# Kernel tuning notes

Hardware: AMD Instinct MI355X
Metric: run time of the kernel (lower is better)

The kernel has to match this reference:

```python
"""Hybrid decoder layer with Hymba-style parallel head groups (causal).

Per layer:
  h = x + W_out( concat[ GLA(head group A), dilated sliding-window attention(head group B) ] )
        where both groups read one RMSNorm(x) through one combined input projection
  h = h + memory cross-attention( RMSNorm(h), RMSNorm(mem) )
  h = h + gated conv-FFN( RMSNorm(h) )
after DEPTH layers: final RMSNorm.

Inputs : x (BATCH, SEQ, D_MODEL), mem (BATCH, MEM_LEN, D_MODEL), per-layer weights stacked
         on a leading DEPTH axis, one T5 relative-bias table rel_bias (REL_BUCKETS, DIL_HEADS)
         shared by all layers.
Output : (BATCH, SEQ, D_MODEL)
"""
import math, functools
import jax, jax.numpy as jnp
from jax import lax
import numpy as np

D_MODEL = 4096
BATCH = 4
SEQ = 4096
DEPTH = 1

MEM_LEN = 256
RMS_EPS = 1e-6
GLA_HEADS = 4
GLA_DV = D_MODEL // 2 // GLA_HEADS
GLA_DK = GLA_DV // 2
GLA_LOWRANK = 16
GLA_TAU = 16.0
GLA_CHUNK = 64
DIL_HEAD_DIM = 128
DIL_HEADS = D_MODEL // 2 // DIL_HEAD_DIM
DIL_CONFIGS = ((128, 1), (512, 4), (2048, 16))
REL_BUCKETS = 32
REL_MAX_DIST = 2048
XATTN_HEADS = 4
XATTN_HEAD_DIM = 128
XATTN_WIDTH = XATTN_HEADS * XATTN_HEAD_DIM
D_FF = ((8 * D_MODEL // 3 + 255) // 256) * 256
CONV_WIDTH = 3
MIX_WIDTH = GLA_HEADS * GLA_DV + DIL_HEADS * DIL_HEAD_DIM
NEG_INF = -1e30


def _proj_sizes():
    return (GLA_HEADS * GLA_DK,
            GLA_HEADS * GLA_DK,
            GLA_HEADS * GLA_DV,
            GLA_LOWRANK,
            GLA_HEADS * GLA_DV,
            DIL_HEADS * DIL_HEAD_DIM,
            DIL_HEADS * DIL_HEAD_DIM,
            DIL_HEADS * DIL_HEAD_DIM)


def rmsnorm(x, g):
    xf = x.astype(jnp.float32)
    y = xf * lax.rsqrt(jnp.mean(xf * xf, axis=-1, keepdims=True) + RMS_EPS)
    return (y * g.astype(jnp.float32)).astype(x.dtype)


def t5_bucket(dist):
    max_exact = REL_BUCKETS // 2
    d_f = jnp.maximum(dist, 1).astype(jnp.float32)
    large = max_exact + (jnp.log(d_f / max_exact) / math.log(REL_MAX_DIST / max_exact)
                         * (REL_BUCKETS - max_exact)).astype(jnp.int32)
    large = jnp.minimum(large, REL_BUCKETS - 1)
    return jnp.where(dist < max_exact, dist, large)


def gla_chunked(q, k, v, g_log):
    """Causal GLA: S_t = diag(a_t) S_{t-1} + k_t^T v_t, o_t = q_t S_t.
    q, k, g_log: (B, S, H, DK) float32 (g_log = log a_t <= 0); v: (B, S, H, DV).
    Returns (B, S, H, DV)."""
    B, S, H, DK = q.shape
    DV = v.shape[-1]
    C = GLA_CHUNK
    N = S // C

    def chunk(t):
        return t.reshape(B, N, C, H, -1).transpose(1, 0, 3, 2, 4)

    q, k, v, g = map(chunk, (q * DK ** -0.5, k, v, g_log))
    b = jnp.cumsum(g, axis=3)
    b_last = b[:, :, :, -1:, :]
    b_mid = b[:, :, :, C // 2:C // 2 + 1, :]
    q_start = q * jnp.exp(b)
    k_end = k * jnp.exp(b_last - b)
    chunk_decay = jnp.exp(b_last[:, :, :, 0, :])

    def step(state, inp):
        q_c, k_c, v_c, dec = inp
        o_c = jnp.einsum('bhcd,bhde->bhce', q_c, state)
        state = state * dec[..., None] + jnp.einsum('bhcd,bhce->bhde', k_c, v_c)
        return state, o_c

    state0 = jnp.zeros((B, H, DK, DV), jnp.float32)
    _, o_inter = lax.scan(step, state0, (q_start, k_end, v, chunk_decay))

    att = jnp.einsum('nbhcd,nbhjd->nbhcj', q * jnp.exp(b - b_mid), k * jnp.exp(b_mid - b))
    att = jnp.where(jnp.tril(jnp.ones((C, C), bool)), att, 0.0)
    o = o_inter + jnp.einsum('nbhcj,nbhje->nbhce', att, v)
    return o.transpose(1, 0, 3, 2, 4).reshape(B, S, H, DV)


def dilated_branch(q, k, v, dilation, steps, rel_bias):
    """One (window, dilation) configuration: each query attends to itself and the
    positions at distances d, 2d, ..., steps*d behind it. Keys are gathered by stride
    (reshape into residue classes mod d) and swept in banded blocks of `steps` queries.
    q, k, v: (B, S, H, E). Returns unnormalised output (B,S,H,E) f32, row max and
    softmax denominator (B,S,H) f32."""
    B, S, H, E = q.shape
    L = S // dilation
    nb = -(-L // steps)
    Lp = nb * steps

    def to_blocks(t):
        t = t.reshape(B, L, dilation, H, E)
        t = jnp.pad(t, ((0, 0), (0, Lp - L), (0, 0), (0, 0), (0, 0)))
        return t.reshape(B, nb, steps, dilation, H, E)

    def with_prev(t):
        prev = jnp.pad(t, ((0, 0), (1, 0), (0, 0), (0, 0), (0, 0), (0, 0)))[:, :-1]
        return jnp.concatenate([prev, t], axis=2)

    qb, kb, vb = to_blocks(q), to_blocks(k), to_blocks(v)
    kw, vw = with_prev(kb), with_prev(vb)
    logits = jnp.einsum('bnqrhe,bnkrhe->bnrhqk', qb, kw,
                        preferred_element_type=jnp.float32) * (E ** -0.5)

    qi = jnp.arange(steps)[:, None]
    kj = jnp.arange(2 * steps)[None, :]
    rel = qi + steps - kj
    band = (rel >= 0) & (rel <= steps)
    key_exists = (jnp.arange(nb)[:, None, None] * steps + kj[None] - steps) >= 0
    valid = band[None] & key_exists
    bias = rel_bias[t5_bucket(jnp.clip(rel, 0, steps) * dilation)].astype(jnp.float32)
    logits = logits + jnp.transpose(bias, (2, 0, 1))[None, None, None]
    logits = jnp.where(valid[None, :, None, None], logits, NEG_INF)

    m = jnp.max(logits, axis=-1)
    p = jnp.exp(logits - m[..., None])
    s = jnp.sum(p, axis=-1)
    o = jnp.einsum('bnrhqk,bnkrhe->bnqrhe', p.astype(v.dtype), vw,
                   preferred_element_type=jnp.float32)

    o = o.reshape(B, Lp, dilation, H, E)[:, :L].reshape(B, S, H, E)
    m = jnp.transpose(m, (0, 1, 4, 2, 3)).reshape(B, Lp, dilation, H)[:, :L].reshape(B, S, H)
    s = jnp.transpose(s, (0, 1, 4, 2, 3)).reshape(B, Lp, dilation, H)[:, :L].reshape(B, S, H)
    return o, m, s


def dilated_attention(q, k, v, rel_bias):
    outs = [dilated_branch(q, k, v, d, w // d, rel_bias) for (w, d) in DIL_CONFIGS]
    m_max = functools.reduce(jnp.maximum, [m for _, m, _ in outs])
    num = jnp.zeros(q.shape, jnp.float32)
    den = jnp.zeros(q.shape[:-1], jnp.float32)
    for o, m, s in outs:
        wgt = jnp.exp(m - m_max)
        num = num + wgt[..., None] * o
        den = den + wgt * s
    return num / den[..., None]


def memory_cross_attention(hn, memn, w_q, w_k, w_v, w_o):
    B, S, _ = hn.shape
    M = memn.shape[1]
    q = (hn @ w_q).reshape(B, S, XATTN_HEADS, XATTN_HEAD_DIM)
    k = (memn @ w_k).reshape(B, M, XATTN_HEADS, XATTN_HEAD_DIM)
    v = (memn @ w_v).reshape(B, M, XATTN_HEADS, XATTN_HEAD_DIM)
    logits = jnp.einsum('bshe,bmhe->bhsm', q, k,
                        preferred_element_type=jnp.float32) * (XATTN_HEAD_DIM ** -0.5)
    p = jax.nn.softmax(logits, axis=-1)
    o = jnp.einsum('bhsm,bmhe->bshe', p.astype(v.dtype), v).reshape(B, S, XATTN_WIDTH)
    return o @ w_o


def causal_dwconv(u, w, b):
    K = w.shape[0]
    S = u.shape[1]
    up = jnp.pad(u, ((0, 0), (K - 1, 0), (0, 0)))
    y = b
    for i in range(K):
        y = y + up[:, i:i + S] * w[i]
    return y


def hybrid_layer(x, mem, rel_bias, norm_mix_g, w_in, gla_w_gate2, gla_b_gate, gla_norm_g,
                 w_out, norm_xattn_g, mem_norm_g, w_xq, w_xk, w_xv, w_xo, norm_ffn_g,
                 w_ffn_gate, w_ffn_up, ffn_conv_w, ffn_conv_b, w_ffn_down):
    B, S, _ = x.shape
    f32 = jnp.float32

    hn = rmsnorm(x, norm_mix_g)
    proj = hn @ w_in
    split_at = np.cumsum(_proj_sizes())[:-1].tolist()
    gq, gk, gv, glr, gr, dq, dk, dv = jnp.split(proj, split_at, axis=-1)

    g_log = jax.nn.log_sigmoid((glr @ gla_w_gate2 + gla_b_gate).astype(f32)) / GLA_TAU
    o_gla = gla_chunked(gq.reshape(B, S, GLA_HEADS, GLA_DK).astype(f32),
                        gk.reshape(B, S, GLA_HEADS, GLA_DK).astype(f32),
                        gv.reshape(B, S, GLA_HEADS, GLA_DV).astype(f32),
                        g_log.reshape(B, S, GLA_HEADS, GLA_DK))
    o_gla = rmsnorm(o_gla, gla_norm_g) * jax.nn.silu(
        gr.astype(f32)).reshape(B, S, GLA_HEADS, GLA_DV)
    o_gla = o_gla.reshape(B, S, GLA_HEADS * GLA_DV)

    o_dil = dilated_attention(dq.reshape(B, S, DIL_HEADS, DIL_HEAD_DIM),
                              dk.reshape(B, S, DIL_HEADS, DIL_HEAD_DIM),
                              dv.reshape(B, S, DIL_HEADS, DIL_HEAD_DIM), rel_bias)
    o_dil = o_dil.reshape(B, S, DIL_HEADS * DIL_HEAD_DIM)

    mix = jnp.concatenate([o_gla, o_dil], axis=-1).astype(x.dtype) @ w_out
    h = x + mix

    h = h + memory_cross_attention(rmsnorm(h, norm_xattn_g), rmsnorm(mem, mem_norm_g),
                                   w_xq, w_xk, w_xv, w_xo)

    hn = rmsnorm(h, norm_ffn_g)
    gate = causal_dwconv(hn @ w_ffn_gate, ffn_conv_w, ffn_conv_b)
    h = h + (jax.nn.silu(gate) * (hn @ w_ffn_up)) @ w_ffn_down
    return h


def setup_inputs(seed: int = 0) -> dict:
    key = jax.random.key(seed)
    ks = jax.random.split(key, 22)
    f32 = jnp.float32

    def nrm(k, shape, scale):
        return jax.random.normal(k, shape, f32) * scale

    def gain(k, shape):
        return 1.0 + 0.05 * jax.random.normal(k, shape, f32)

    L = DEPTH
    n_cols = sum(_proj_sizes())
    return {
        'x': nrm(ks[0], (BATCH, SEQ, D_MODEL), 1.0),
        'mem': nrm(ks[1], (BATCH, MEM_LEN, D_MODEL), 1.0),
        'rel_bias': nrm(ks[2], (REL_BUCKETS, DIL_HEADS), 0.5),
        'norm_mix_g': gain(ks[3], (L, D_MODEL)),
        'w_in': nrm(ks[4], (L, D_MODEL, n_cols), D_MODEL ** -0.5),
        'gla_w_gate2': nrm(ks[5], (L, GLA_LOWRANK, GLA_HEADS * GLA_DK), GLA_LOWRANK ** -0.5),
        'gla_b_gate': nrm(ks[6], (L, GLA_HEADS * GLA_DK), 0.1),
        'gla_norm_g': gain(ks[7], (L, GLA_DV)),
        'w_out': nrm(ks[8], (L, MIX_WIDTH, D_MODEL), MIX_WIDTH ** -0.5),
        'norm_xattn_g': gain(ks[9], (L, D_MODEL)),
        'mem_norm_g': gain(ks[10], (L, D_MODEL)),
        'w_xq': nrm(ks[11], (L, D_MODEL, XATTN_WIDTH), D_MODEL ** -0.5),
        'w_xk': nrm(ks[12], (L, D_MODEL, XATTN_WIDTH), D_MODEL ** -0.5),
        'w_xv': nrm(ks[13], (L, D_MODEL, XATTN_WIDTH), D_MODEL ** -0.5),
        'w_xo': nrm(ks[14], (L, XATTN_WIDTH, D_MODEL), XATTN_WIDTH ** -0.5),
        'norm_ffn_g': gain(ks[15], (L, D_MODEL)),
        'w_ffn_gate': nrm(ks[16], (L, D_MODEL, D_FF), D_MODEL ** -0.5),
        'w_ffn_up': nrm(ks[17], (L, D_MODEL, D_FF), D_MODEL ** -0.5),
        'ffn_conv_w': nrm(ks[18], (L, CONV_WIDTH, D_FF), CONV_WIDTH ** -0.5),
        'ffn_conv_b': nrm(ks[19], (L, D_FF), 0.02),
        'w_ffn_down': nrm(ks[20], (L, D_FF, D_MODEL), D_FF ** -0.5),
        'final_norm_g': gain(ks[21], (D_MODEL,)),
    }


def reference(x, mem, rel_bias, norm_mix_g, w_in, gla_w_gate2, gla_b_gate, gla_norm_g,
              w_out, norm_xattn_g, mem_norm_g, w_xq, w_xk, w_xv, w_xo, norm_ffn_g,
              w_ffn_gate, w_ffn_up, ffn_conv_w, ffn_conv_b, w_ffn_down, final_norm_g):
    h = x
    for i in range(DEPTH):
        h = hybrid_layer(h, mem, rel_bias, norm_mix_g[i], w_in[i], gla_w_gate2[i],
                         gla_b_gate[i], gla_norm_g[i], w_out[i], norm_xattn_g[i],
                         mem_norm_g[i], w_xq[i], w_xk[i], w_xv[i], w_xo[i], norm_ffn_g[i],
                         w_ffn_gate[i], w_ffn_up[i], ffn_conv_w[i], ffn_conv_b[i],
                         w_ffn_down[i])
    return rmsnorm(h, final_norm_g)
```

## Files before the change

### kernel.hip

```cpp
#include <hip/hip_runtime.h>
#include <hip/hip_bf16.h>
#include <cstdio>
#include <cstdint>
#include <cmath>
#include <type_traits>
#ifndef MK_N_LAUNCHES
#define MK_N_LAUNCHES 1
#endif
namespace pg8 {
#define PG8_LAS __attribute__((address_space(3)))
typedef unsigned short bf16_t;
typedef short bf16x8 __attribute__((ext_vector_type(8)));
typedef float f32x4 __attribute__((ext_vector_type(4)));
typedef unsigned u32x4 __attribute__((ext_vector_type(4)));
constexpr int BM = 256, BK = 64, HALF = 128, HTB = HALF * BK * 2  , STAGE_BYTES = 8 * HTB, NXCD = 8, WGM = 8;

__host__ __device__ __forceinline__ int lds_byte(int r, int c) { const int st = (r >> 4) * 2 + (c >> 5), rr = r & 15, cc = c & 31, ob = rr * 64 + cc * 2; return st * 1024 + (ob ^ (((ob >> 9) & 1) << 5)); }
__host__ __device__ __forceinline__ void stage_rc(int b, int& R, int& C) { const int st = b / 1024, sb = b % 1024, swz = sb ^ (((sb >> 9) & 1) << 5); R = (st >> 1) * 16 + swz / 64; C = (st & 1) * 32 + (swz % 64) / 2; }
__host__ __device__ __forceinline__ int perm32(int rho) { const int n = rho >> 4, i = rho & 15; return 8 * (i >> 2) + 4 * n + (i & 3); }

struct Unit { int pm, pn; };
struct Gemm { const bf16_t* A; const bf16_t* Bt; int M, N, K; };

struct StaticOrder {
    int nM, nN, nwg, G, c;
    __host__ __device__ void init(int M, int N, int G_, int c_) { nM = M / BM; nN = N / BM; nwg = nM * nN; G = G_; c = c_; }
    __host__ __device__ bool next(int i, Unit& u) const {
        const long L = (long)i * G + c; if (L >= nwg) return false;
        int wgid = (int)L; { const int q = nwg / NXCD, r = nwg % NXCD, xcd = wgid % NXCD, off = wgid / NXCD; wgid = (xcd < r ? xcd * (q + 1) : r * (q + 1) + (xcd - r) * q) + off; }
        const int nig = WGM * nN, gid = wgid / nig, fm = gid * WGM, gsz = (nM - fm) < WGM ? (nM - fm) : WGM;
        u.pm = fm + ((wgid % nig) % gsz); u.pn = (wgid % nig) / gsz; return true;
    }
    __device__ __forceinline__ void a_ready(const Unit&) const {}
    __device__ __forceinline__ void done(const Unit&) const {}
};

__device__ __forceinline__ unsigned cvt_pk_bf16(float lo, float hi) { unsigned r; asm volatile("v_cvt_pk_bf16_f32 %0, %1, %2" : "=v"(r) : "v"(lo), "v"(hi)); return r; }
typedef float f32x2 __attribute__((ext_vector_type(2)));
typedef unsigned u32x2 __attribute__((ext_vector_type(2)));
typedef int i32x4 __attribute__((ext_vector_type(4)));
constexpr float RMS_EPS = 1e-6f;
constexpr float SS_SCALE = 1048576.0f;
__device__ __forceinline__ float rstd_of(const unsigned long long* ss, int row, float inv_n) { return 1.0f / sqrtf((float)ss[row] * (inv_n / SS_SCALE) + RMS_EPS); }

struct Seg { bf16_t* base; int ld; int col0; int pad; };
struct EpiProj {
    static constexpr bool PERM = true, AFTER_DRAIN = false, PREFETCH = false, I8 = false; typedef f32x4 AccT;
    bf16_t *gq, *gk, *gv, *gr, *dqkv;
    __device__ __forceinline__ void operator()(const f32x4 (&acc)[2][2][4][2], const Unit& u, int wr, int wc, int fr, int fq) const {
        const int colt = u.pn * BM; const int row0 = u.pm * BM + wr * 64 + fr;
        if (colt < 6144) {
            bf16_t* base; int ld, c0;
            if (colt < 1024) { base = gq; ld = 1024; c0 = colt; } else if (colt < 2048) { base = gk; ld = 1024; c0 = colt - 1024; }
            else if (colt < 4096) { base = gv; ld = 2048; c0 = colt - 2048; } else { base = gr; ld = 2048; c0 = colt - 4096; }
            const int col0 = c0 + wc * 32 + 8 * fq;
#pragma unroll
            for (int ai = 0; ai < 2; ++ai)
#pragma unroll
                for (int m = 0; m < 4; ++m) { bf16_t* rowp = base + (size_t)(row0 + ai * HALF + m * 16) * ld + col0;
#pragma unroll
                    for (int bj = 0; bj < 2; ++bj) { const f32x4 v0 = acc[ai][bj][m][0], v1 = acc[ai][bj][m][1];
                        u32x4 w; w.x = cvt_pk_bf16(v0[0], v0[1]); w.y = cvt_pk_bf16(v0[2], v0[3]); w.z = cvt_pk_bf16(v1[0], v1[1]); w.w = cvt_pk_bf16(v1[2], v1[3]);
                        __builtin_nontemporal_store(w, (u32x4*)(rowp + bj * HALF)); } }
        } else {
            const int c = colt - 6144, ten = c >> 11, h0 = (c & 2047) >> 7;
            bf16_t* base = dqkv + (size_t)ten * ((size_t)16384 * 2048) + wc * 32 + 8 * fq;
#pragma unroll
            for (int ai = 0; ai < 2; ++ai)
#pragma unroll
                for (int m = 0; m < 4; ++m) { const int row = row0 + ai * HALF + m * 16, b = row >> 12, sq = row & 4095;
#pragma unroll
                    for (int bj = 0; bj < 2; ++bj) { const f32x4 v0 = acc[ai][bj][m][0], v1 = acc[ai][bj][m][1];
                        u32x4 w; w.x = cvt_pk_bf16(v0[0], v0[1]); w.y = cvt_pk_bf16(v0[2], v0[3]); w.z = cvt_pk_bf16(v1[0], v1[1]); w.w = cvt_pk_bf16(v1[2], v1[3]);
                        __builtin_nontemporal_store(w, (u32x4*)(base + ((size_t)((b * 16 + h0 + bj) * 4096 + sq)) * 128)); } }
        }
    }
};
struct EpiProjQ {
    static constexpr bool PERM = true, AFTER_DRAIN = false, PREFETCH = false, I8 = true; typedef i32x4 AccT;
    bf16_t* dqkv; const float* rsc; const unsigned* cmax;
    __device__ __forceinline__ void operator()(const i32x4 (&acc)[2][2][4][2], const Unit& u, int wr, int wc, int fr, int fq) const {
        const int c = u.pn * BM, ten = c >> 11, h0 = (c & 2047) >> 7; const int row0 = u.pm * BM + wr * 64 + fr;
        bf16_t* base = dqkv + (size_t)ten * ((size_t)16384 * 2048) + wc * 32 + 8 * fq;
        float cs[2][8];
#pragma unroll
        for (int bj = 0; bj < 2; ++bj) { const u32x4 m0 = *(const u32x4*)(cmax + c + bj * HALF + wc * 32 + 8 * fq), m1 = *(const u32x4*)(cmax + c + bj * HALF + wc * 32 + 8 * fq + 4);
            cs[bj][0] = __uint_as_float(m0.x) * (1.0f / 127.0f); cs[bj][1] = __uint_as_float(m0.y) * (1.0f / 127.0f); cs[bj][2] = __uint_as_float(m0.z) * (1.0f / 127.0f); cs[bj][3] = __uint_as_float(m0.w) * (1.0f / 127.0f);
            cs[bj][4] = __uint_as_float(m1.x) * (1.0f / 127.0f); cs[bj][5] = __uint_as_float(m1.y) * (1.0f / 127.0f); cs[bj][6] = __uint_as_float(m1.z) * (1.0f / 127.0f); cs[bj][7] = __uint_as_float(m1.w) * (1.0f / 127.0f); }
#pragma unroll
        for (int ai = 0; ai < 2; ++ai)
#pragma unroll
            for (int m = 0; m < 4; ++m) { const int row = row0 + ai * HALF + m * 16, b = row >> 12, sq = row & 4095; const float rs = rsc[row];
#pragma unroll
                for (int bj = 0; bj < 2; ++bj) { const i32x4 a0 = acc[ai][bj][m][0], a1 = acc[ai][bj][m][1];
                    u32x4 w; w.x = cvt_pk_bf16((float)a0[0] * (rs * cs[bj][0]), (float)a0[1] * (rs * cs[bj][1])); w.y = cvt_pk_bf16((float)a0[2] * (rs * cs[bj][2]), (float)a0[3] * (rs * cs[bj][3]));
                    w.z = cvt_pk_bf16((float)a1[0] * (rs * cs[bj][4]), (float)a1[1] * (rs * cs[bj][5])); w.w = cvt_pk_bf16((float)a1[2] * (rs * cs[bj][6]), (float)a1[3] * (rs * cs[bj][7]));
                    __builtin_nontemporal_store(w, (u32x4*)(base + ((size_t)((b * 16 + h0 + bj) * 4096 + sq)) * 128)); } }
    }
};
struct EpiScaleBf16 {
    static constexpr bool PERM = true, AFTER_DRAIN = false, PREFETCH = false, I8 = false; typedef f32x4 AccT;
    bf16_t* O; int ldc; const unsigned long long* ss; float inv_n;
    __device__ __forceinline__ void operator()(const f32x4 (&acc)[2][2][4][2], const Unit& u, int wr, int wc, int fr, int fq) const {
        const int row0 = u.pm * BM + wr * 64 + fr, col0 = u.pn * BM + wc * 32 + 8 * fq;
#pragma unroll
        for (int ai = 0; ai < 2; ++ai)
#pragma unroll
            for (int m = 0; m < 4; ++m) { const int row = row0 + ai * HALF + m * 16; const float rs = ss ? rstd_of(ss, row, inv_n) : 1.0f; bf16_t* rowp = O + (size_t)row * ldc + col0;
#pragma unroll
                for (int bj = 0; bj < 2; ++bj) { const f32x4 v0 = acc[ai][bj][m][0] * rs, v1 = acc[ai][bj][m][1] * rs;
                    u32x4 w; w.x = cvt_pk_bf16(v0[0], v0[1]); w.y = cvt_pk_bf16(v0[2], v0[3]); w.z = cvt_pk_bf16(v1[0], v1[1]); w.w = cvt_pk_bf16(v1[2], v1[3]);
                    *(u32x4*)(rowp + bj * HALF) = w; } }
    }
};
struct EpiResid {
    static constexpr bool PERM = true, AFTER_DRAIN = false, PREFETCH = false, I8 = false; typedef f32x4 AccT;
    const float* base32; const bf16_t* base16; bf16_t* hb; unsigned long long* ss; int ldc; unsigned* amax;
    __device__ __forceinline__ void operator()(const f32x4 (&acc)[2][2][4][2], const Unit& u, int wr, int wc, int fr, int fq) const {
        const int row0 = u.pm * BM + wr * 64 + fr, col0 = u.pn * BM + wc * 32 + 8 * fq;
        f32x4 bc[2][2], bn[2][2]; u32x4 hc[2], hn[2];
#define EPR_LOAD(d32, d16, g) do { const size_t o_ = (size_t)(row0 + ((g) >> 2) * HALF + ((g) & 3) * 16) * ldc + col0; \
        if (base32) { d32[0][0] = *(const f32x4*)(base32 + o_); d32[0][1] = *(const f32x4*)(base32 + o_ + 4); d32[1][0] = *(const f32x4*)(base32 + o_ + HALF); d32[1][1] = *(const f32x4*)(base32 + o_ + HALF + 4); } \
        else { d16[0] = *(const u32x4*)(base16 + o_); d16[1] = *(const u32x4*)(base16 + o_ + HALF); } } while (0)
        EPR_LOAD(bc, hc, 0);
#pragma unroll
        for (int g = 0; g < 8; ++g) {
            const int ai = g >> 2, m = g & 3; const int row = row0 + ai * HALF + m * 16; const size_t off = (size_t)row * ldc + col0; float s = 0.f; float mx = 0.f;
            if (g < 7) EPR_LOAD(bn, hn, g + 1);
#pragma unroll
            for (int bj = 0; bj < 2; ++bj) {
                f32x4 b0, b1;
                if (base32) { b0 = bc[bj][0]; b1 = bc[bj][1]; }
                else { const u32x4 w = hc[bj]; b0 = (f32x4){__uint_as_float(w.x << 16), __uint_as_float(w.x & 0xffff0000u), __uint_as_float(w.y << 16), __uint_as_float(w.y & 0xffff0000u)};
                                              b1 = (f32x4){__uint_as_float(w.z << 16), __uint_as_float(w.z & 0xffff0000u), __uint_as_float(w.w << 16), __uint_as_float(w.w & 0xffff0000u)}; }
                const f32x4 v0 = acc[ai][bj][m][0] + b0, v1 = acc[ai][bj][m][1] + b1;
                s += (v0[0] * v0[0] + v0[1] * v0[1]) + (v0[2] * v0[2] + v0[3] * v0[3]) + (v1[0] * v1[0] + v1[1] * v1[1]) + (v1[2] * v1[2] + v1[3] * v1[3]);
                if (amax) { const f32x4 a0 = __builtin_elementwise_abs(v0), a1 = __builtin_elementwise_abs(v1); mx = fmaxf(mx, fmaxf(fmaxf(fmaxf(a0[0], a0[1]), fmaxf(a0[2], a0[3])), fmaxf(fmaxf(a1[0], a1[1]), fmaxf(a1[2], a1[3])))); }
                u32x4 w; w.x = cvt_pk_bf16(v0[0], v0[1]); w.y = cvt_pk_bf16(v0[2], v0[3]); w.z = cvt_pk_bf16(v1[0], v1[1]); w.w = cvt_pk_bf16(v1[2], v1[3]); *(u32x4*)(hb + off + bj * HALF) = w; }
            s += __shfl_xor(s, 16); s += __shfl_xor(s, 32);
            if (ss && fq == 0) atomicAdd(ss + row, (unsigned long long)(s * SS_SCALE + 0.5f));
            if (amax) { mx = fmaxf(mx, __shfl_xor(mx, 16)); mx = fmaxf(mx, __shfl_xor(mx, 32)); if (fq == 0) atomicMax(amax + row, __float_as_uint(mx)); }
#pragma unroll
            for (int bj = 0; bj < 2; ++bj) { bc[bj][0] = bn[bj][0]; bc[bj][1] = bn[bj][1]; hc[bj] = hn[bj]; }
            asm volatile("" ::: "memory");
        }
#undef EPR_LOAD
    }
};
template <bool Q> struct EpiGateUpT {
    static constexpr bool PERM = true, AFTER_DRAIN = false, PREFETCH = true, I8 = Q; typedef typename std::conditional<Q, i32x4, f32x4>::type AccT;
    static constexpr int AUXN = 1024;
    bf16_t* act; int ldc; const unsigned long long* ss; float inv_n; const float* cw; const float* cb; float* GF; float* UF; float* GL; int nff;
    PG8_LAS float* aux;
    const unsigned* colmax; const unsigned* amax;
    __device__ __forceinline__ float colscale(int tid, int pn) const { return Q ? __uint_as_float(colmax[(tid >> 7) * nff + pn * HALF + (tid & 127)]) * (1.0f / 127.0f) : 1.0f; }
    __device__ __forceinline__ float rowscale(unsigned long long s2, unsigned am) const { const float r = 1.0f / sqrtf((float)s2 * (inv_n / SS_SCALE) + RMS_EPS); return Q ? r * __uint_as_float(am) * (1.0f / 127.0f) : r; }
    __device__ __forceinline__ void prefetch(const Unit& u, int par) const {
        int tid = (int)threadIdx.x; asm volatile("" : "+v"(tid)); const int arr = tid >> 7, ch = tid & 127;
        const float v = arr < 3 ? cw[arr * nff + u.pn * HALF + ch] : cb[u.pn * HALF + ch];
        PG8_LAS float* a = aux + par * AUXN; a[tid] = v;
        if (tid < 256) { a[512 + tid] = colscale(tid, u.pn); const int row = u.pm * BM + tid; a[768 + tid] = rowscale(ss[row], Q ? amax[row] : 0u); }
    }
    __device__ __forceinline__ void run(const AccT (&acc)[2][2][4][2], const Unit& u, int wr, int wc, int fr, int fq, int par, const Unit& nxt) const {
        int tid = (int)threadIdx.x; asm volatile("" : "+v"(tid)); const int arr = tid >> 7, chn = tid & 127;
        const float nv = arr < 3 ? cw[arr * nff + nxt.pn * HALF + chn] : cb[nxt.pn * HALF + chn];
        const int nrow = nxt.pm * BM + (tid & 255);
        const unsigned long long nss = ss[nrow]; const unsigned nam = Q ? amax[nrow] : 0u; const float ncs = colscale(tid & 255, nxt.pn);
        const PG8_LAS float* a = aux + par * AUXN;
        const int c0 = wc * 32 + 8 * fq;
        const int ch0 = u.pn * HALF + c0;
        float w0[8], w1[8], w2[8], bb[8], sg[8], su[8];
#pragma unroll
        for (int h4 = 0; h4 < 2; ++h4) { const f32x4 x0 = *(const PG8_LAS f32x4*)(a + c0 + 4 * h4), x1 = *(const PG8_LAS f32x4*)(a + 128 + c0 + 4 * h4), x2 = *(const PG8_LAS f32x4*)(a + 256 + c0 + 4 * h4), x3 = *(const PG8_LAS f32x4*)(a + 384 + c0 + 4 * h4);
            const f32x4 x4 = *(const PG8_LAS f32x4*)(a + 512 + c0 + 4 * h4), x5 = *(const PG8_LAS f32x4*)(a + 640 + c0 + 4 * h4);
#pragma unroll
            for (int j = 0; j < 4; ++j) { w0[4 * h4 + j] = x0[j]; w1[4 * h4 + j] = x1[j]; w2[4 * h4 + j] = x2[j]; bb[4 * h4 + j] = x3[j]; sg[4 * h4 + j] = x4[j]; su[4 * h4 + j] = x5[j]; } }
#pragma unroll
        for (int ai = 0; ai < 2; ++ai) {
            const int blk = (u.pm * BM + ai * HALF + wr * 64) >> 6;
            float pg[8];
#pragma unroll
            for (int e = 0; e < 8; ++e) pg[e] = 0.f;
#pragma unroll
            for (int m = 0; m < 4; ++m) {
                const int lrow = ai * HALF + wr * 64 + m * 16 + fr; const int row = u.pm * BM + lrow; const float rs = a[768 + lrow];
                float g[8], up[8], av[8];
#pragma unroll
                for (int n = 0; n < 2; ++n)
#pragma unroll
                    for (int j = 0; j < 4; ++j) {
                        if constexpr (Q) { g[4 * n + j] = (float)acc[ai][0][m][n][j] * (rs * sg[4 * n + j]); up[4 * n + j] = (float)acc[ai][1][m][n][j] * (rs * su[4 * n + j]); }
                        else { g[4 * n + j] = acc[ai][0][m][n][j] * rs; up[4 * n + j] = acc[ai][1][m][n][j] * rs; } }
#pragma unroll
                for (int e = 0; e < 8; ++e) {
                    const int gi = __float_as_int(g[e]), pi = __float_as_int(pg[e]);
                    const float p1 = __int_as_float(__builtin_amdgcn_update_dpp(__builtin_amdgcn_update_dpp(0, pi, 0x121, 0xf, 0xf, false), gi, 0x111, 0xf, 0xf, false));
                    const float p2 = __int_as_float(__builtin_amdgcn_update_dpp(__builtin_amdgcn_update_dpp(0, pi, 0x122, 0xf, 0xf, false), gi, 0x112, 0xf, 0xf, false));
                    const float y = bb[e] + w0[e] * p2 + w1[e] * p1 + w2[e] * g[e];
                    av[e] = y * __builtin_amdgcn_rcpf(1.0f + __expf(-y)) * up[e];
                }
                if (m > 0 || fr >= 2) { u32x4 w; w.x = cvt_pk_bf16(av[0], av[1]); w.y = cvt_pk_bf16(av[2], av[3]); w.z = cvt_pk_bf16(av[4], av[5]); w.w = cvt_pk_bf16(av[6], av[7]);
                    __builtin_nontemporal_store(w, (u32x4*)(act + (size_t)row * ldc + ch0)); }
                if (m == 0 && fr < 2) { float* gp = GF + ((size_t)blk * 2 + fr) * nff + ch0; float* upp = UF + ((size_t)blk * 2 + fr) * nff + ch0;
                    *(f32x4*)gp = (f32x4){g[0], g[1], g[2], g[3]}; *(f32x4*)(gp + 4) = (f32x4){g[4], g[5], g[6], g[7]};
                    *(f32x4*)upp = (f32x4){up[0], up[1], up[2], up[3]}; *(f32x4*)(upp + 4) = (f32x4){up[4], up[5], up[6], up[7]}; }
                if (m == 3 && fr >= 14) { float* gp = GL + ((size_t)blk * 2 + (fr - 14)) * nff + ch0;
                    *(f32x4*)gp = (f32x4){g[0], g[1], g[2], g[3]}; *(f32x4*)(gp + 4) = (f32x4){g[4], g[5], g[6], g[7]}; }
#pragma unroll
                for (int e = 0; e < 8; ++e) pg[e] = g[e];
            }
        }
        PG8_LAS float* an = aux + (par ^ 1) * AUXN; an[tid] = nv;
        if (tid < 256) { an[512 + tid] = ncs; an[768 + tid] = rowscale(nss, nam); }
    }
};
typedef EpiGateUpT<false> EpiGateUp;
typedef EpiGateUpT<true> EpiGateUpQ;
struct EpiNull {
    static constexpr bool PERM = true, AFTER_DRAIN = false, PREFETCH = false, I8 = false; typedef f32x4 AccT;
    __device__ __forceinline__ void operator()(const f32x4 (&acc)[2][2][4][2], const Unit& u, int wr, int wc, int fr, int fq) const {
#pragma unroll
        for (int ai = 0; ai < 2; ++ai)
#pragma unroll
            for (int bj = 0; bj < 2; ++bj)
#pragma unroll
                for (int m = 0; m < 4; ++m)
#pragma unroll
                    for (int n = 0; n < 2; ++n) asm volatile("" :: "v"(acc[ai][bj][m][n]));
    }
};
template <bool I8> __device__ __forceinline__ auto pg8_mma(bf16x8 b, bf16x8 a, typename std::conditional<I8, i32x4, f32x4>::type c) {
    if constexpr (I8) return __builtin_amdgcn_mfma_i32_16x16x64_i8(__builtin_bit_cast(i32x4, b), __builtin_bit_cast(i32x4, a), c, 0, 0, 0);
    else return __builtin_amdgcn_mfma_f32_16x16x32_bf16(b, a, c, 0, 0, 0);
}
template <class Epi, class Sched, bool ALIGN_EPI = false, bool SP2 = false>
__device__ __forceinline__ void gemm_phase(PG8_LAS unsigned char* lds, const Gemm g, const Sched& S, const Epi& E) {
    const int tid = threadIdx.x, wid = __builtin_amdgcn_readfirstlane(tid >> 6), lane = tid & 63, wr = wid >> 2, wc = wid & 3, fr = lane & 15, fq = lane >> 4;
    const int K = g.K, nt = K / BK;
    unsigned voffA[2], voffB[2];
#pragma unroll
    for (int i = 0; i < 2; ++i) { int R, C; stage_rc(tid * 16 + i * 8192, R, C); const int Rb = Epi::PERM ? ((R & ~31) + perm32(R & 31)) : R;
        voffA[i] = (unsigned)(R * K + C) * 2u; voffB[i] = (unsigned)(Rb * K + C) * 2u; }
    const size_t kstep = (size_t)(BK * 2);
    const size_t hstep = (size_t)HALF * K * 2;
    const size_t tstep = 2 * hstep;
    const unsigned ldsw = (unsigned)wid * 1024u;
    const int aoff = lds_byte(wr * 64 + fr, fq * 8), boff = lds_byte(wc * 32 + fr, fq * 8);
#define PG8_SA(b, h) (((b) * 2 + (h)) * HTB)
#define PG8_SB(b, h) ((4 + (b) * 2 + (h)) * HTB)
#define PG8_STAGE(bufoff, gbase, voff) do { _Pragma("unroll") for (int _i = 0; _i < 2; ++_i) \
        __builtin_amdgcn_global_load_lds((const unsigned*)((const char*)(gbase) + (voff)[_i]), (PG8_LAS unsigned*)(lds + (bufoff) + ldsw + _i * 8192), 16, 0, 0); } while (0)
#define PG8_LDA(dst, b, h) do { _Pragma("unroll") for (int m = 0; m < 4; ++m) _Pragma("unroll") for (int k = 0; k < 2; ++k) dst[m][k] = *(const PG8_LAS bf16x8*)(lds + PG8_SA(b, h) + aoff + m * 2048 + k * 1024); } while (0)
#define PG8_LDB(dst, b, h) do { _Pragma("unroll") for (int n = 0; n < 2; ++n) _Pragma("unroll") for (int k = 0; k < 2; ++k) dst[n][k] = *(const PG8_LAS bf16x8*)(lds + PG8_SB(b, h) + boff + n * 2048 + k * 1024); } while (0)
#define PG8_MMA(ai, bj, At, Bt) do { __builtin_amdgcn_s_setprio(1); _Pragma("unroll") for (int m = 0; m < 4; ++m) _Pragma("unroll") for (int n = 0; n < 2; ++n) _Pragma("unroll") for (int k = 0; k < 2; ++k) \
        acc[ai][bj][m][n] = pg8_mma<Epi::I8>(Bt[n][k], At[m][k], acc[ai][bj][m][n]); __builtin_amdgcn_s_setprio(0); } while (0)
#define PG8_WAIT_V(n) asm volatile("s_waitcnt vmcnt(" #n ")" ::: "memory")
#define PG8_WAIT_L(n) asm volatile("s_waitcnt lgkmcnt(" #n ")" ::: "memory")
#define PG8_BAR __builtin_amdgcn_s_barrier()
#define PG8_SCHED __builtin_amdgcn_sched_barrier(0)
    Unit cur, nxt; int ui = 0;
    if (!S.next(0, cur)) return;
    typedef typename Epi::AccT AccT; AccT acc[2][2][4][2];
#pragma unroll
    for (int a = 0; a < 2; ++a)
#pragma unroll
        for (int b = 0; b < 2; ++b)
#pragma unroll
            for (int m = 0; m < 4; ++m)
#pragma unroll
                for (int n = 0; n < 2; ++n) acc[a][b][m][n] = AccT{};
    bf16x8 At[4][2], B0[2][2], B1[2][2];
    const char* cA = (const char*)g.A + (size_t)cur.pm * tstep; const char* cB = (const char*)g.Bt + (size_t)cur.pn * tstep;
    S.a_ready(cur);
    if constexpr (Epi::PREFETCH) E.prefetch(cur, 0);
    if constexpr (SP2) {
// ... 860 lines not shown
        const float gv[8] = {bflo(gw.x), bfhi(gw.x), bflo(gw.y), bfhi(gw.y), bflo(gw.z), bfhi(gw.z), bflo(gw.w), bfhi(gw.w)};
#pragma unroll
        for (int e = 0; e < 8; ++e) y[e] *= gv[e] / (1.0f + __expf(-gv[e]));
        v4u o = {pk2(y[0], y[1]), pk2(y[2], y[3]), pk2(y[4], y[5]), pk2(y[6], y[7])};
        *(GAS v4u*)(MIX + (size_t)t * DM + h * 512 + 8 * lane) = o;
    }
    {
        const int hd = lane >> 2;
        float m2[3], l[3];
#pragma unroll
        for (int c = 0; c < 3; ++c) { const f32x2 v = *(const GAS f32x2*)(LSE + (((size_t)c * M + t) * 16 + hd) * 2); m2[c] = v.x; l[c] = v.y; }
        const float mx = fmaxf(m2[0], fmaxf(m2[1], m2[2]));
        float wgt[3]; float den = 0.f;
#pragma unroll
        for (int c = 0; c < 3; ++c) { wgt[c] = __builtin_amdgcn_exp2f(m2[c] - mx) * l[c]; den += wgt[c]; }
        const float rden = 1.0f / den;
        float acc[32];
#pragma unroll
        for (int e = 0; e < 32; ++e) acc[e] = 0.f;
#pragma unroll
        for (int c = 0; c < 3; ++c) { const float wc = wgt[c] * rden; const GAS v4u* p = (const GAS v4u*)(OC + (size_t)c * M * 2048 + ((size_t)((t >> 12) * 16 + hd) * SEQ + (t & 4095)) * 128 + 32 * (lane & 3));
#pragma unroll
            for (int q = 0; q < 4; ++q) { const v4u v = p[q];
                acc[8 * q + 0] += wc * bflo(v.x); acc[8 * q + 1] += wc * bfhi(v.x); acc[8 * q + 2] += wc * bflo(v.y); acc[8 * q + 3] += wc * bfhi(v.y);
                acc[8 * q + 4] += wc * bflo(v.z); acc[8 * q + 5] += wc * bfhi(v.z); acc[8 * q + 6] += wc * bflo(v.w); acc[8 * q + 7] += wc * bfhi(v.w); } }
        GAS v4u* op = (GAS v4u*)(MIX + (size_t)t * DM + 2048 + 32 * lane);
#pragma unroll
        for (int q = 0; q < 4; ++q) { v4u o = {pk2(acc[8 * q], acc[8 * q + 1]), pk2(acc[8 * q + 2], acc[8 * q + 3]), pk2(acc[8 * q + 4], acc[8 * q + 5]), pk2(acc[8 * q + 6], acc[8 * q + 7])}; op[q] = o; }
    }
}
__device__ __forceinline__ void halo_fix(Frame& F) {
    const int tid = tid_now();
    const float* GF = (const float*)(F.ws + WS_HALO); const float* UF = GF + HALO_ONE / 4; const float* GL = UF + HALO_ONE / 4;
    bf16* ACT = (bf16*)(F.ws + WS_ACT); const float* cw = F.kin[18]; const float* cb = F.kin[19];
    const int total = 256 * 2 * (DFF / 4);
    for (int i = blockIdx.x * 512 + tid; i < total; i += F.G * 512) {
        const int c4 = i % (DFF / 4), j = (i / (DFF / 4)) & 1, blk = i / (DFF / 2), ch = 4 * c4;
        const bool first = (blk & 63) == 0;
        const f32x4 g0 = *(const GAS f32x4*)(GF + ((size_t)blk * 2 + j) * DFF + ch), uu = *(const GAS f32x4*)(UF + ((size_t)blk * 2 + j) * DFF + ch);
        const f32x4 z = {0.f, 0.f, 0.f, 0.f};
        f32x4 g1, g2;
        if (j == 0) { g1 = first ? z : *(const GAS f32x4*)(GL + ((size_t)(blk - 1) * 2 + 1) * DFF + ch); g2 = first ? z : *(const GAS f32x4*)(GL + ((size_t)(blk - 1) * 2 + 0) * DFF + ch); }
        else { g1 = *(const GAS f32x4*)(GF + ((size_t)blk * 2 + 0) * DFF + ch); g2 = first ? z : *(const GAS f32x4*)(GL + ((size_t)(blk - 1) * 2 + 1) * DFF + ch); }
        const f32x4 w0 = *(const GAS f32x4*)(cw + ch), w1 = *(const GAS f32x4*)(cw + DFF + ch), w2 = *(const GAS f32x4*)(cw + 2 * DFF + ch), bb = *(const GAS f32x4*)(cb + ch);
        float a[4];
#pragma unroll
        for (int e = 0; e < 4; ++e) { const float y = bb[e] + w0[e] * g2[e] + w1[e] * g1[e] + w2[e] * g0[e]; a[e] = y / (1.0f + __expf(-y)) * uu[e]; }
        v2u o = {pk2(a[0], a[1]), pk2(a[2], a[3])};
        *(GAS v2u*)(ACT + (size_t)(64 * blk + j) * DFF + ch) = o;
    }
}
__device__ __forceinline__ void final_norm_row(Frame& F, int t, int lane) {
    const unsigned long long* ss = (const unsigned long long*)(F.ws + WS_CTL + CTL_SS) + 2 * (size_t)M;
    const float r = 1.0f / sqrtf((float)ss[t] * ((1.0f / 4096.0f) / 1048576.0f) + RMS_EPS);
    const GAS v4u* hr = (const GAS v4u*)((const bf16*)(F.ws + WS_XN) + (size_t)t * DM) + lane; GAS f32x4* xr = (GAS f32x4*)(F.out + (size_t)t * DM) + 2 * lane; const GAS f32x4* gr = (const GAS f32x4*)F.kin[21] + 2 * lane;
#pragma unroll
    for (int j = 0; j < 8; ++j) { const v4u w = hr[64 * j]; const f32x4 g0 = gr[128 * j], g1 = gr[128 * j + 1];
        xr[128 * j] = (f32x4){bflo(w.x) * r * g0.x, bfhi(w.x) * r * g0.y, bflo(w.y) * r * g0.z, bfhi(w.y) * r * g0.w};
        xr[128 * j + 1] = (f32x4){bflo(w.z) * r * g1.x, bfhi(w.z) * r * g1.y, bflo(w.w) * r * g1.z, bfhi(w.w) * r * g1.w}; }
}

__device__ __forceinline__ void quant_row(Frame& F, int t, int lane) {
    const unsigned* amax = (const unsigned*)(F.ws + WS_CTL + CTL_AMAX); const float am = __uint_as_float(amax[t]); const float inv = am > 0.f ? 127.0f / am : 0.f;
    const GAS v4u* hr = (const GAS v4u*)((const bf16*)(F.ws + WS_XN) + (size_t)t * DM) + lane; GAS v2u* qr = (GAS v2u*)((signed char*)(F.ws + WS_H2Q) + (size_t)t * DM) + lane;
#pragma unroll
    for (int j = 0; j < 8; ++j) { const v4u w = hr[64 * j];
        const float v[8] = {bflo(w.x), bfhi(w.x), bflo(w.y), bfhi(w.y), bflo(w.z), bfhi(w.z), bflo(w.w), bfhi(w.w)}; unsigned q[2] = {0u, 0u};
#pragma unroll
        for (int e = 0; e < 8; ++e) { const float r = fminf(fmaxf(__builtin_rintf(v[e] * inv), -127.f), 127.f); q[e >> 2] |= ((unsigned)(int)r & 0xffu) << (8 * (e & 3)); }
        qr[64 * j] = (v2u){q[0], q[1]}; }
}
typedef att::BlockRef<att::bf16, att::bf16> ABlk;
__device__ __forceinline__ ABlk dil_item(unsigned char* ws, int L) {
    const int bh = L / 48, rem = L - 48 * bh, cfg = rem >> 4, x = rem & 15, h = bh & 15, b = bh >> 4;
    const int d = cfg == 0 ? 1 : (cfg == 1 ? 4 : 16);
    const int r = cfg == 0 ? 0 : (cfg == 1 ? (x >> 2) : x), qb = cfg == 0 ? x : (cfg == 1 ? (x & 3) : 0);
    const att::bf16* DQ = (const att::bf16*)(ws + WS_DQKV); const att::bf16* DK = DQ + (size_t)M * 2048; const att::bf16* DV = DK + (size_t)M * 2048;
    const int sq = r + d * 256 * qb, tq = b * SEQ + sq; const size_t hb = (size_t)(b * 16 + h) * SEQ;
    ABlk R;
    R.Q = DQ + (hb + sq) * 128; R.K = DK + (hb + r) * 128; R.V = DV + (hb + r) * 128;
// ... 212 lines not shown
```

Measured before the change: 5.176 ms.

## Permute gate/up A-row layout so causal conv taps stay in-lane, fold scales into weights

Adds a PERMA row permutation to the A-operand load offsets for the gate/up FFN GEMM, so each lane holds four consecutive sequence rows. The depthwise causal conv can then mostly use in-register neighbours, with only one DPP shift per tap instead of chained DPP per element. The per-column int8 scales and the -log2e factor are folded into the prefetched conv weights and bias, so SiLU uses exp2/rcp on packed f32x2 math. The halo-fix path is changed to match the new scaling. This reworks the epilogue and halo store indexing, which risks correctness errors at the block boundaries and in the sign convention used for the up branch.

Result: no change. 5.139 ms (-0.7%).

```diff
diff --git a/kernel.hip b/kernel.hip
--- a/kernel.hip
+++ b/kernel.hip
@@ -39,13 +39,15 @@
 typedef float f32x2 __attribute__((ext_vector_type(2)));
 typedef unsigned u32x2 __attribute__((ext_vector_type(2)));
 typedef int i32x4 __attribute__((ext_vector_type(4)));
+typedef __bf16 bf16x2v __attribute__((ext_vector_type(2)));
+__device__ __forceinline__ unsigned cvtpk_e(float lo, float hi) { f32x2 v = {lo, hi}; bf16x2v b = __builtin_convertvector(v, bf16x2v); return __builtin_bit_cast(unsigned, b); }
 constexpr float RMS_EPS = 1e-6f;
 constexpr float SS_SCALE = 1048576.0f;
 __device__ __forceinline__ float rstd_of(const unsigned long long* ss, int row, float inv_n) { return 1.0f / sqrtf((float)ss[row] * (inv_n / SS_SCALE) + RMS_EPS); }
 
 struct Seg { bf16_t* base; int ld; int col0; int pad; };
 struct EpiProj {
-    static constexpr bool PERM = true, AFTER_DRAIN = false, PREFETCH = false, I8 = false; typedef f32x4 AccT;
+    static constexpr bool PERM = true, PERMA = false, AFTER_DRAIN = false, PREFETCH = false, I8 = false; typedef f32x4 AccT;
     bf16_t *gq, *gk, *gv, *gr, *dqkv;
     __device__ __forceinline__ void operator()(const f32x4 (&acc)[2][2][4][2], const Unit& u, int wr, int wc, int fr, int fq) const {
         const int colt = u.pn * BM; const int row0 = u.pm * BM + wr * 64 + fr;
@@ -77,7 +79,7 @@
     }
 };
 struct EpiProjQ {
-    static constexpr bool PERM = true, AFTER_DRAIN = false, PREFETCH = false, I8 = true; typedef i32x4 AccT;
+    static constexpr bool PERM = true, PERMA = false, AFTER_DRAIN = false, PREFETCH = false, I8 = true; typedef i32x4 AccT;
     bf16_t* dqkv; const float* rsc; const unsigned* cmax;
     __device__ __forceinline__ void operator()(const i32x4 (&acc)[2][2][4][2], const Unit& u, int wr, int wc, int fr, int fq) const {
         const int c = u.pn * BM, ten = c >> 11, h0 = (c & 2047) >> 7; const int row0 = u.pm * BM + wr * 64 + fr;
@@ -99,7 +101,7 @@
     }
 };
 struct EpiScaleBf16 {
-    static constexpr bool PERM = true, AFTER_DRAIN = false, PREFETCH = false, I8 = false; typedef f32x4 AccT;
+    static constexpr bool PERM = true, PERMA = false, AFTER_DRAIN = false, PREFETCH = false, I8 = false; typedef f32x4 AccT;
     bf16_t* O; int ldc; const unsigned long long* ss; float inv_n;
     __device__ __forceinline__ void operator()(const f32x4 (&acc)[2][2][4][2], const Unit& u, int wr, int wc, int fr, int fq) const {
         const int row0 = u.pm * BM + wr * 64 + fr, col0 = u.pn * BM + wc * 32 + 8 * fq;
@@ -114,7 +116,7 @@
     }
 };
 struct EpiResid {
-    static constexpr bool PERM = true, AFTER_DRAIN = false, PREFETCH = false, I8 = false; typedef f32x4 AccT;
+    static constexpr bool PERM = true, PERMA = false, AFTER_DRAIN = false, PREFETCH = false, I8 = false; typedef f32x4 AccT;
     const float* base32; const bf16_t* base16; bf16_t* hb; unsigned long long* ss; int ldc; unsigned* amax;
     __device__ __forceinline__ void operator()(const f32x4 (&acc)[2][2][4][2], const Unit& u, int wr, int wc, int fr, int fq) const {
         const int row0 = u.pm * BM + wr * 64 + fr, col0 = u.pn * BM + wc * 32 + 8 * fq;
@@ -148,76 +150,84 @@
     }
 };
 template <bool Q> struct EpiGateUpT {
-    static constexpr bool PERM = true, AFTER_DRAIN = false, PREFETCH = true, I8 = Q; typedef typename std::conditional<Q, i32x4, f32x4>::type AccT;
+    static constexpr bool PERM = true, PERMA = true, AFTER_DRAIN = false, PREFETCH = true, I8 = Q; typedef typename std::conditional<Q, i32x4, f32x4>::type AccT;
     static constexpr int AUXN = 1024;
+    static constexpr float NLOG2E = -1.4426950408889634f, NLN2 = -0.6931471805599453f;
     bf16_t* act; int ldc; const unsigned long long* ss; float inv_n; const float* cw; const float* cb; float* GF; float* UF; float* GL; int nff;
     PG8_LAS float* aux;
     const unsigned* colmax; const unsigned* amax;
-    __device__ __forceinline__ float colscale(int tid, int pn) const { return Q ? __uint_as_float(colmax[(tid >> 7) * nff + pn * HALF + (tid & 127)]) * (1.0f / 127.0f) : 1.0f; }
     __device__ __forceinline__ float rowscale(unsigned long long s2, unsigned am) const { const float r = 1.0f / sqrtf((float)s2 * (inv_n / SS_SCALE) + RMS_EPS); return Q ? r * __uint_as_float(am) * (1.0f / 127.0f) : r; }
     __device__ __forceinline__ void prefetch(const Unit& u, int par) const {
-        int tid = (int)threadIdx.x; asm volatile("" : "+v"(tid)); const int arr = tid >> 7, ch = tid & 127;
-        const float v = arr < 3 ? cw[arr * nff + u.pn * HALF + ch] : cb[u.pn * HALF + ch];
+        int tid = (int)threadIdx.x; asm volatile("" : "+v"(tid)); const int arr = tid >> 7, c = u.pn * HALF + (tid & 127);
+        const float gs = Q ? __uint_as_float(colmax[c]) * (1.0f / 127.0f) : 1.0f;
+        const float v = (arr < 3 ? cw[arr * nff + c] * gs : cb[c]) * NLOG2E;
         PG8_LAS float* a = aux + par * AUXN; a[tid] = v;
-        if (tid < 256) { a[512 + tid] = colscale(tid, u.pn); const int row = u.pm * BM + tid; a[768 + tid] = rowscale(ss[row], Q ? amax[row] : 0u); }
+        if (tid < 128) a[512 + tid] = (Q ? __uint_as_float(colmax[nff + c]) * (1.0f / 127.0f) : 1.0f) * NLN2;
+        if (tid < 256) { const int row = u.pm * BM + tid; a[768 + tid] = rowscale(ss[row], Q ? amax[row] : 0u); }
     }
     __device__ __forceinline__ void run(const AccT (&acc)[2][2][4][2], const Unit& u, int wr, int wc, int fr, int fq, int par, const Unit& nxt) const {
-        int tid = (int)threadIdx.x; asm volatile("" : "+v"(tid)); const int arr = tid >> 7, chn = tid & 127;
-        const float nv = arr < 3 ? cw[arr * nff + nxt.pn * HALF + chn] : cb[nxt.pn * HALF + chn];
+        int tid = (int)threadIdx.x; asm volatile("" : "+v"(tid)); const int arr = tid >> 7, cn = nxt.pn * HALF + (tid & 127);
+        const float ncw = arr < 3 ? cw[arr * nff + cn] : cb[cn];
+        const unsigned ncg = Q ? colmax[cn] : 0u, ncu = Q ? colmax[nff + cn] : 0u;
         const int nrow = nxt.pm * BM + (tid & 255);
-        const unsigned long long nss = ss[nrow]; const unsigned nam = Q ? amax[nrow] : 0u; const float ncs = colscale(tid & 255, nxt.pn);
+        const unsigned long long nss = ss[nrow]; const unsigned nam = Q ? amax[nrow] : 0u;
         const PG8_LAS float* a = aux + par * AUXN;
         const int c0 = wc * 32 + 8 * fq;
         const int ch0 = u.pn * HALF + c0;
-        float w0[8], w1[8], w2[8], bb[8], sg[8], su[8];
+        f32x2 w0[4], w1[4], w2[4], bb[4], sl[4];
 #pragma unroll
         for (int h4 = 0; h4 < 2; ++h4) { const f32x4 x0 = *(const PG8_LAS f32x4*)(a + c0 + 4 * h4), x1 = *(const PG8_LAS f32x4*)(a + 128 + c0 + 4 * h4), x2 = *(const PG8_LAS f32x4*)(a + 256 + c0 + 4 * h4), x3 = *(const PG8_LAS f32x4*)(a + 384 + c0 + 4 * h4);
-            const f32x4 x4 = *(const PG8_LAS f32x4*)(a + 512 + c0 + 4 * h4), x5 = *(const PG8_LAS f32x4*)(a + 640 + c0 + 4 * h4);
-#pragma unroll
-            for (int j = 0; j < 4; ++j) { w0[4 * h4 + j] = x0[j]; w1[4 * h4 + j] = x1[j]; w2[4 * h4 + j] = x2[j]; bb[4 * h4 + j] = x3[j]; sg[4 * h4 + j] = x4[j]; su[4 * h4 + j] = x5[j]; } }
+            const f32x4 x4 = *(const PG8_LAS f32x4*)(a + 512 + c0 + 4 * h4);
+#pragma unroll
+            for (int q = 0; q < 2; ++q) { w0[2 * h4 + q] = (f32x2){x0[2 * q], x0[2 * q + 1]}; w1[2 * h4 + q] = (f32x2){x1[2 * q], x1[2 * q + 1]}; w2[2 * h4 + q] = (f32x2){x2[2 * q], x2[2 * q + 1]};
+                bb[2 * h4 + q] = (f32x2){x3[2 * q], x3[2 * q + 1]}; sl[2 * h4 + q] = (f32x2){x4[2 * q], x4[2 * q + 1]}; } }
 #pragma unroll
         for (int ai = 0; ai < 2; ++ai) {
+            const int lrow0 = ai * HALF + wr * 64 + fr * 4;
             const int blk = (u.pm * BM + ai * HALF + wr * 64) >> 6;
-            float pg[8];
-#pragma unroll
-            for (int e = 0; e < 8; ++e) pg[e] = 0.f;
+            const f32x4 rs4 = *(const PG8_LAS f32x4*)(a + 768 + lrow0);
+            bf16_t* arow = act + (size_t)(u.pm * BM + lrow0) * ldc + ch0;
+            f32x2 g[4][4];
+#pragma unroll
+            for (int m = 0; m < 4; ++m)
+#pragma unroll
+                for (int p = 0; p < 4; ++p) g[m][p] = (f32x2){(float)acc[ai][0][m][p >> 1][2 * (p & 1)], (float)acc[ai][0][m][p >> 1][2 * (p & 1) + 1]} * rs4[m];
+            f32x2 gm1[4], gm2[4];
+#pragma unroll
+            for (int p = 0; p < 4; ++p) {
+                gm1[p] = (f32x2){__int_as_float(__builtin_amdgcn_update_dpp(0, __float_as_int(g[3][p][0]), 0x111, 0xf, 0xf, true)), __int_as_float(__builtin_amdgcn_update_dpp(0, __float_as_int(g[3][p][1]), 0x111, 0xf, 0xf, true))};
+                gm2[p] = (f32x2){__int_as_float(__builtin_amdgcn_update_dpp(0, __float_as_int(g[2][p][0]), 0x111, 0xf, 0xf, true)), __int_as_float(__builtin_amdgcn_update_dpp(0, __float_as_int(g[2][p][1]), 0x111, 0xf, 0xf, true))}; }
 #pragma unroll
             for (int m = 0; m < 4; ++m) {
-                const int lrow = ai * HALF + wr * 64 + m * 16 + fr; const int row = u.pm * BM + lrow; const float rs = a[768 + lrow];
-                float g[8], up[8], av[8];
-#pragma unroll
-                for (int n = 0; n < 2; ++n)
-#pragma unroll
-                    for (int j = 0; j < 4; ++j) {
-                        if constexpr (Q) { g[4 * n + j] = (float)acc[ai][0][m][n][j] * (rs * sg[4 * n + j]); up[4 * n + j] = (float)acc[ai][1][m][n][j] * (rs * su[4 * n + j]); }
-                        else { g[4 * n + j] = acc[ai][0][m][n][j] * rs; up[4 * n + j] = acc[ai][1][m][n][j] * rs; } }
-#pragma unroll
-                for (int e = 0; e < 8; ++e) {
-                    const int gi = __float_as_int(g[e]), pi = __float_as_int(pg[e]);
-                    const float p1 = __int_as_float(__builtin_amdgcn_update_dpp(__builtin_amdgcn_update_dpp(0, pi, 0x121, 0xf, 0xf, false), gi, 0x111, 0xf, 0xf, false));
-                    const float p2 = __int_as_float(__builtin_amdgcn_update_dpp(__builtin_amdgcn_update_dpp(0, pi, 0x122, 0xf, 0xf, false), gi, 0x112, 0xf, 0xf, false));
-                    const float y = bb[e] + w0[e] * p2 + w1[e] * p1 + w2[e] * g[e];
-                    av[e] = y * __builtin_amdgcn_rcpf(1.0f + __expf(-y)) * up[e];
+                u32x4 w; f32x2 upv[4];
+#pragma unroll
+                for (int p = 0; p < 4; ++p) {
+                    const f32x2 r1 = m >= 1 ? g[m >= 1 ? m - 1 : 0][p] : gm1[p], r2 = m >= 2 ? g[m >= 2 ? m - 2 : 0][p] : (m == 1 ? gm1[p] : gm2[p]);
+                    const f32x2 y = bb[p] + w2[p] * g[m][p] + w1[p] * r1 + w0[p] * r2;
+                    const f32x2 d = (f32x2){__builtin_amdgcn_exp2f(y[0]), __builtin_amdgcn_exp2f(y[1])} + 1.0f;
+                    const f32x2 sg = {__builtin_amdgcn_rcpf(d[0]), __builtin_amdgcn_rcpf(d[1])};
+                    upv[p] = (f32x2){(float)acc[ai][1][m][p >> 1][2 * (p & 1)], (float)acc[ai][1][m][p >> 1][2 * (p & 1) + 1]} * (sl[p] * rs4[m]);
+                    const f32x2 av = y * sg * upv[p];
+                    w[p] = cvtpk_e(av[0], av[1]);
                 }
-                if (m > 0 || fr >= 2) { u32x4 w; w.x = cvt_pk_bf16(av[0], av[1]); w.y = cvt_pk_bf16(av[2], av[3]); w.z = cvt_pk_bf16(av[4], av[5]); w.w = cvt_pk_bf16(av[6], av[7]);
-                    __builtin_nontemporal_store(w, (u32x4*)(act + (size_t)row * ldc + ch0)); }
-                if (m == 0 && fr < 2) { float* gp = GF + ((size_t)blk * 2 + fr) * nff + ch0; float* upp = UF + ((size_t)blk * 2 + fr) * nff + ch0;
-                    *(f32x4*)gp = (f32x4){g[0], g[1], g[2], g[3]}; *(f32x4*)(gp + 4) = (f32x4){g[4], g[5], g[6], g[7]};
-                    *(f32x4*)upp = (f32x4){up[0], up[1], up[2], up[3]}; *(f32x4*)(upp + 4) = (f32x4){up[4], up[5], up[6], up[7]}; }
-                if (m == 3 && fr >= 14) { float* gp = GL + ((size_t)blk * 2 + (fr - 14)) * nff + ch0;
-                    *(f32x4*)gp = (f32x4){g[0], g[1], g[2], g[3]}; *(f32x4*)(gp + 4) = (f32x4){g[4], g[5], g[6], g[7]}; }
-#pragma unroll
-                for (int e = 0; e < 8; ++e) pg[e] = g[e];
+                if (m >= 2 || fr != 0) __builtin_nontemporal_store(w, (u32x4*)(arow + (size_t)m * ldc));
+                if (m < 2 && fr == 0) { float* gp = GF + ((size_t)blk * 2 + m) * nff + ch0; float* upp = UF + ((size_t)blk * 2 + m) * nff + ch0;
+                    *(f32x4*)gp = (f32x4){g[m][0][0], g[m][0][1], g[m][1][0], g[m][1][1]}; *(f32x4*)(gp + 4) = (f32x4){g[m][2][0], g[m][2][1], g[m][3][0], g[m][3][1]};
+                    *(f32x4*)upp = (f32x4){upv[0][0], upv[0][1], upv[1][0], upv[1][1]}; *(f32x4*)(upp + 4) = (f32x4){upv[2][0], upv[2][1], upv[3][0], upv[3][1]}; }
+                if (m >= 2 && fr == 15) { float* gp = GL + ((size_t)blk * 2 + (m - 2)) * nff + ch0;
+                    *(f32x4*)gp = (f32x4){g[m][0][0], g[m][0][1], g[m][1][0], g[m][1][1]}; *(f32x4*)(gp + 4) = (f32x4){g[m][2][0], g[m][2][1], g[m][3][0], g[m][3][1]}; }
             }
         }
-        PG8_LAS float* an = aux + (par ^ 1) * AUXN; an[tid] = nv;
-        if (tid < 256) { an[512 + tid] = ncs; an[768 + tid] = rowscale(nss, nam); }
+        PG8_LAS float* an = aux + (par ^ 1) * AUXN;
+        an[tid] = (arr < 3 ? ncw * (Q ? __uint_as_float(ncg) * (1.0f / 127.0f) : 1.0f) : ncw) * NLOG2E;
+        if (tid < 128) an[512 + tid] = (Q ? __uint_as_float(ncu) * (1.0f / 127.0f) : 1.0f) * NLN2;
+        if (tid < 256) an[768 + tid] = rowscale(nss, nam);
     }
 };
 typedef EpiGateUpT<false> EpiGateUp;
 typedef EpiGateUpT<true> EpiGateUpQ;
 struct EpiNull {
-    static constexpr bool PERM = true, AFTER_DRAIN = false, PREFETCH = false, I8 = false; typedef f32x4 AccT;
+    static constexpr bool PERM = true, PERMA = false, AFTER_DRAIN = false, PREFETCH = false, I8 = false; typedef f32x4 AccT;
     __device__ __forceinline__ void operator()(const f32x4 (&acc)[2][2][4][2], const Unit& u, int wr, int wc, int fr, int fq) const {
 #pragma unroll
         for (int ai = 0; ai < 2; ++ai)
@@ -240,7 +250,8 @@
     unsigned voffA[2], voffB[2];
 #pragma unroll
     for (int i = 0; i < 2; ++i) { int R, C; stage_rc(tid * 16 + i * 8192, R, C); const int Rb = Epi::PERM ? ((R & ~31) + perm32(R & 31)) : R;
-        voffA[i] = (unsigned)(R * K + C) * 2u; voffB[i] = (unsigned)(Rb * K + C) * 2u; }
+        const int Ra = Epi::PERMA ? ((R & 64) | ((R & 15) << 2) | ((R >> 4) & 3)) : R;
+        voffA[i] = (unsigned)(Ra * K + C) * 2u; voffB[i] = (unsigned)(Rb * K + C) * 2u; }
     const size_t kstep = (size_t)(BK * 2);
     const size_t hstep = (size_t)HALF * K * 2;
     const size_t tstep = 2 * hstep;
@@ -1167,7 +1178,7 @@
 __device__ __forceinline__ void halo_fix(Frame& F) {
     const int tid = tid_now();
     const float* GF = (const float*)(F.ws + WS_HALO); const float* UF = GF + HALO_ONE / 4; const float* GL = UF + HALO_ONE / 4;
-    bf16* ACT = (bf16*)(F.ws + WS_ACT); const float* cw = F.kin[18]; const float* cb = F.kin[19];
+    bf16* ACT = (bf16*)(F.ws + WS_ACT); const float* cw = F.kin[18]; const float* cb = F.kin[19]; const unsigned* colmax = (const unsigned*)(F.ws + WS_CTL + CTL_COLMAX);
     const int total = 256 * 2 * (DFF / 4);
     for (int i = blockIdx.x * 512 + tid; i < total; i += F.G * 512) {
         const int c4 = i % (DFF / 4), j = (i / (DFF / 4)) & 1, blk = i / (DFF / 2), ch = 4 * c4;
@@ -1180,7 +1191,8 @@
         const f32x4 w0 = *(const GAS f32x4*)(cw + ch), w1 = *(const GAS f32x4*)(cw + DFF + ch), w2 = *(const GAS f32x4*)(cw + 2 * DFF + ch), bb = *(const GAS f32x4*)(cb + ch);
         float a[4];
 #pragma unroll
-        for (int e = 0; e < 4; ++e) { const float y = bb[e] + w0[e] * g2[e] + w1[e] * g1[e] + w2[e] * g0[e]; a[e] = y / (1.0f + __expf(-y)) * uu[e]; }
+        for (int e = 0; e < 4; ++e) { const float sg = FFN_I8 ? __uint_as_float(colmax[ch + e]) * (1.0f / 127.0f) : 1.0f;
+            const float y = bb[e] + sg * (w0[e] * g2[e] + w1[e] * g1[e] + w2[e] * g0[e]); a[e] = y / (1.0f + __expf(-y)) * (uu[e] * -1.4426950408889634f); }
         v2u o = {pk2(a[0], a[1]), pk2(a[2], a[3])};
         *(GAS v2u*)(ACT + (size_t)(64 * blk + j) * DFF + ch) = o;
     }
```
